# Kernel tuning notes

Measured on AMD Instinct MI355X. Metric: run time of the kernel, lower is better.

Reference implementation:

```python
"""One inference step of a 2-layer hybrid streaming encoder trunk (Hymba-style parallel head groups).

Each layer: x += W_out[ retention_group(n) || shortconv_group(n) ] with n = RMSNorm(x), where both
head groups read slices of ONE combined input projection of n; then x += SqReLU-MLP(RMSNorm(x)).
A final RMSNorm is applied. Retention is multi-scale per-head exponential decay (RetNet), computed in
its chunkwise-recurrent form (chunks of CHUNK frames, scan over chunks) with rotary q/k and a
per-head group norm + swish output gate. The short-conv group computes B * conv3(C * h) with a causal
depthwise width-3 convolution.

Inputs:
  x_prompt   (BATCH, SEQ, D_MODEL)            first SEQ frames of BATCH new streams, positions 0..SEQ-1
  x_sample   (DEC_BATCH, DEC_SEQ, D_MODEL)     next frames of running streams, positions PAST_LEN..PAST_LEN+DEC_SEQ-1
  state_ret  (DEPTH, DEC_BATCH, N_RET_HEADS, RET_HEAD_DIM, RET_HEAD_DIM)  retention state after PAST_LEN frames
  state_conv (DEPTH, DEC_BATCH, CONV_K-1, CONV_WIDTH)   last 2 conv-input rows (C*h) of the past
  weights (stacked over DEPTH where per-layer).
Returns tuple:
  (y_prompt         (BATCH, SEQ, D_MODEL),
   y_sample         (DEC_BATCH, DEC_SEQ, D_MODEL),
   new_ret_prompt   (DEPTH, BATCH, N_RET_HEADS, RET_HEAD_DIM, RET_HEAD_DIM),
   new_conv_prompt  (DEPTH, BATCH, CONV_K-1, CONV_WIDTH),
   new_ret_sample   (DEPTH, DEC_BATCH, N_RET_HEADS, RET_HEAD_DIM, RET_HEAD_DIM),
   new_conv_sample  (DEPTH, DEC_BATCH, CONV_K-1, CONV_WIDTH))
"""
import jax, jax.numpy as jnp
from jax import lax

D_MODEL = 1024
BATCH = 8
SEQ = 4096
DEPTH = 2
DEC_BATCH = 16
DEC_SEQ = 16
PAST_LEN = 2048

CHUNK = 64
MIX_WIDTH = D_MODEL
RET_WIDTH = MIX_WIDTH // 2
CONV_WIDTH = MIX_WIDTH - RET_WIDTH
N_RET_HEADS = 4
RET_HEAD_DIM = RET_WIDTH // N_RET_HEADS
CONV_K = 3
D_FF = 4 * D_MODEL
ROPE_BASE = 10000.0
RMS_EPS = 1e-6
GN_EPS = 1e-5
IN_COLS = 4 * RET_WIDTH + 3 * CONV_WIDTH
SPLITS = [RET_WIDTH, 2 * RET_WIDTH, 3 * RET_WIDTH, 4 * RET_WIDTH,
          4 * RET_WIDTH + CONV_WIDTH, 4 * RET_WIDTH + 2 * CONV_WIDTH]


def rms_norm(x, w):
    xf = x.astype(jnp.float32)
    y = xf * lax.rsqrt(jnp.mean(xf * xf, axis=-1, keepdims=True) + RMS_EPS)
    return (y * w.astype(jnp.float32)).astype(x.dtype)


def retention_log_decay():
    return jnp.log(1.0 - jnp.exp2(-5.0 - jnp.arange(N_RET_HEADS, dtype=jnp.float32)))


def rope(x, pos):
    half = RET_HEAD_DIM // 2
    inv = ROPE_BASE ** (-jnp.arange(half, dtype=jnp.float32) / half)
    ang = pos.astype(jnp.float32)[:, None] * inv[None, :]
    cos = jnp.cos(ang)[None, :, None, :]
    sin = jnp.sin(ang)[None, :, None, :]
    x1, x2 = x[..., :half], x[..., half:]
    return jnp.concatenate([x1 * cos - x2 * sin, x1 * sin + x2 * cos], axis=-1)


def retention_chunkwise(q, k, v, r0, chunk):
    """o_n = sum_{m<=n} gamma^(n-m) (q_n . k_m) v_m, via chunkwise recurrence.
    q, k, v (B, L, H, d) float32; r0 (B, H, d, d). Returns o (B, L, H, d), final state."""
    b, l, h, d = q.shape
    nc = l // chunk

    def to_chunks(t):
        return t.reshape(b, nc, chunk, h, d).transpose(1, 0, 3, 2, 4)

    lg = retention_log_decay()
    idx = jnp.arange(chunk, dtype=jnp.float32)
    diff = idx[:, None] - idx[None, :]
    causal = diff >= 0
    dmat = jnp.where(causal[None], jnp.exp(jnp.where(causal, diff, 0.0)[None] * lg[:, None, None]), 0.0)
    q_dec = jnp.exp((idx[None, :] + 1.0) * lg[:, None])
    k_dec = jnp.exp((chunk - 1.0 - idx[None, :]) * lg[:, None])
    chunk_dec = jnp.exp(chunk * lg)

    def step(r, qkv):
        qc, kc, vc = qkv
        s = jnp.einsum('bhnd,bhmd->bhnm', qc, kc) * dmat[None]
        o = (jnp.einsum('bhnm,bhmv->bhnv', s, vc)
             + jnp.einsum('bhnd,bhdv->bhnv', qc * q_dec[None, :, :, None], r))
        r = (r * chunk_dec[None, :, None, None]
             + jnp.einsum('bhmd,bhmv->bhdv', kc * k_dec[None, :, :, None], vc))
        return r, o

    r_final, o = lax.scan(step, r0, (to_chunks(q), to_chunks(k), to_chunks(v)))
    o = o.transpose(1, 0, 3, 2, 4).reshape(b, l, h, d)
    return o, r_final


def hybrid_layer(x, pos, r0, conv_buf, chunk, ln1_w, w_in, conv_w, ret_norm_w, w_out,
                 ln2_w, w_up, w_down):
    b, l, _ = x.shape
    n = rms_norm(x, ln1_w)
    proj = n @ w_in
    q, k, v, g, gate_b, gate_c, hc = jnp.split(proj, SPLITS, axis=-1)

    shp = (b, l, N_RET_HEADS, RET_HEAD_DIM)
    qf = rope(q.reshape(shp).astype(jnp.float32), pos)
    kf = rope(k.reshape(shp).astype(jnp.float32), pos) * (RET_HEAD_DIM ** -0.5)
    vf = v.reshape(shp).astype(jnp.float32)
    o, r_new = retention_chunkwise(qf, kf, vf, r0.astype(jnp.float32), chunk)
    mu = jnp.mean(o, axis=-1, keepdims=True)
    oc = o - mu
    o = oc * lax.rsqrt(jnp.mean(oc * oc, axis=-1, keepdims=True) + GN_EPS)
    o = o.reshape(b, l, RET_WIDTH) * ret_norm_w.astype(jnp.float32)
    ret_out = (jax.nn.silu(g.astype(jnp.float32)) * o).astype(x.dtype)

    u = gate_c * hc
    padded = jnp.concatenate([conv_buf.astype(u.dtype), u], axis=1)
    z = padded[:, 0:l] * conv_w[:, 0]
    for j in range(1, CONV_K):
        z = z + padded[:, j:j + l] * conv_w[:, j]
    conv_out = gate_b * z
    new_buf = padded[:, l:]

    x = x + jnp.concatenate([ret_out, conv_out], axis=-1) @ w_out

    h2 = rms_norm(x, ln2_w)
    x = x + jnp.square(jax.nn.relu(h2 @ w_up)) @ w_down
    return x, r_new, new_buf


def setup_inputs(seed: int = 0) -> dict:
    key = jax.random.key(seed)
    ks = jax.random.split(key, 13)
    f32 = jnp.float32
    nrm = jax.random.normal
    return {
        "x_prompt": nrm(ks[0], (BATCH, SEQ, D_MODEL), f32),
        "x_sample": nrm(ks[1], (DEC_BATCH, DEC_SEQ, D_MODEL), f32),
        "state_ret": 0.1 * nrm(ks[2], (DEPTH, DEC_BATCH, N_RET_HEADS, RET_HEAD_DIM, RET_HEAD_DIM), f32),
        "state_conv": nrm(ks[3], (DEPTH, DEC_BATCH, CONV_K - 1, CONV_WIDTH), f32),
        "ln1_w": 1.0 + 0.02 * nrm(ks[4], (DEPTH, D_MODEL), f32),
        "w_in": nrm(ks[5], (DEPTH, D_MODEL, IN_COLS), f32) * D_MODEL ** -0.5,
        "conv_w": nrm(ks[6], (DEPTH, CONV_WIDTH, CONV_K), f32) * CONV_K ** -0.5,
        "ret_norm_w": 1.0 + 0.02 * nrm(ks[7], (DEPTH, RET_WIDTH), f32),
        "w_out": nrm(ks[8], (DEPTH, MIX_WIDTH, D_MODEL), f32) * MIX_WIDTH ** -0.5,
        "ln2_w": 1.0 + 0.02 * nrm(ks[9], (DEPTH, D_MODEL), f32),
        "w_mlp_up": nrm(ks[10], (DEPTH, D_MODEL, D_FF), f32) * D_MODEL ** -0.5,
        "w_mlp_down": nrm(ks[11], (DEPTH, D_FF, D_MODEL), f32) * D_FF ** -0.5,
        "ln_f_w": 1.0 + 0.02 * nrm(ks[12], (D_MODEL,), f32),
    }


def reference(x_prompt, x_sample, state_ret, state_conv, ln1_w, w_in, conv_w, ret_norm_w,
              w_out, ln2_w, w_mlp_up, w_mlp_down, ln_f_w):
    b_p, l_p, _ = x_prompt.shape
    b_s, l_s, _ = x_sample.shape
    pos_p = jnp.arange(l_p)
    pos_s = PAST_LEN + jnp.arange(l_s)
    chunk_p = min(CHUNK, l_p)
    chunk_s = l_s

    xp, xs = x_prompt, x_sample
    ret_p, conv_p, ret_s, conv_s = [], [], [], []
    for i in range(DEPTH):
        r0_p = jnp.zeros((b_p, N_RET_HEADS, RET_HEAD_DIM, RET_HEAD_DIM), jnp.float32)
        buf0_p = jnp.zeros((b_p, CONV_K - 1, CONV_WIDTH), x_prompt.dtype)
        xp, rp, bp = hybrid_layer(xp, pos_p, r0_p, buf0_p, chunk_p, ln1_w[i], w_in[i], conv_w[i],
                                  ret_norm_w[i], w_out[i], ln2_w[i], w_mlp_up[i], w_mlp_down[i])
        xs, rs, bs = hybrid_layer(xs, pos_s, state_ret[i], state_conv[i], chunk_s, ln1_w[i], w_in[i],
                                  conv_w[i], ret_norm_w[i], w_out[i], ln2_w[i], w_mlp_up[i],
                                  w_mlp_down[i])
        ret_p.append(rp)
        conv_p.append(bp)
        ret_s.append(rs)
        conv_s.append(bs)

    y_prompt = rms_norm(xp, ln_f_w)
    y_sample = rms_norm(xs, ln_f_w)
    new_ret_prompt = jnp.stack(ret_p).astype(state_ret.dtype)
    new_conv_prompt = jnp.stack(conv_p).astype(state_conv.dtype)
    new_ret_sample = jnp.stack(ret_s).astype(state_ret.dtype)
    new_conv_sample = jnp.stack(conv_s).astype(state_conv.dtype)
    return (y_prompt, y_sample, new_ret_prompt, new_conv_prompt, new_ret_sample, new_conv_sample)
```

## Files before the change

### kernel.hip

```cpp
#include <hip/hip_runtime.h>
#include <hip/hip_cooperative_groups.h>
#include <cstdio>
#include <cstdint>
namespace cg = cooperative_groups;
namespace pg8 {
#define PG8_LAS __attribute__((address_space(3)))
typedef unsigned short bf16_t;
typedef short bf16x8 __attribute__((ext_vector_type(8)));
typedef float f32x4 __attribute__((ext_vector_type(4)));
typedef unsigned u32x4 __attribute__((ext_vector_type(4)));
constexpr int BM = 256, BK = 64, HALF = 128, HTB = HALF * BK * 2  , STAGE_BYTES = 8 * HTB, NXCD = 8, WGM = 8;

__host__ __device__ __forceinline__ int lds_byte(int r, int c) { const int st = (r >> 4) * 2 + (c >> 5), rr = r & 15, cc = c & 31, ob = rr * 64 + cc * 2; return st * 1024 + (ob ^ (((ob >> 9) & 1) << 5)); }
__host__ __device__ __forceinline__ void stage_rc(int b, int& R, int& C) { const int st = b / 1024, sb = b % 1024, swz = sb ^ (((sb >> 9) & 1) << 5); R = (st >> 1) * 16 + swz / 64; C = (st & 1) * 32 + (swz % 64) / 2; }
__host__ __device__ __forceinline__ int perm32(int rho) { const int n = rho >> 4, i = rho & 15; return 8 * (i >> 2) + 4 * n + (i & 3); }

struct Unit { int pm, pn, idx; };
struct Gemm { const bf16_t* A; const bf16_t* Bt; int M, N, K, Kloop; };

struct StaticOrder {
    int nM, nN, nwg, G, c;
    __host__ __device__ __forceinline__ void init(int M, int N, int G_, int c_) { nM = M / BM; nN = N / BM; nwg = nM * nN; G = G_; c = c_; }
    __host__ __device__ __forceinline__ void map(int L, int& pm, int& pn) const {
        int wgid = L; { const int q = nwg / NXCD, r = nwg % NXCD, xcd = wgid % NXCD, off = wgid / NXCD; wgid = (xcd < r ? xcd * (q + 1) : r * (q + 1) + (xcd - r) * q) + off; }
// ... 288 lines not shown
            PG8_WAIT_V(8); PG8_WAIT_L(0); PG8_BAR; PG8_MMA(0, 0, At, B0); PG8_MMA(0, 1, At, B1); PG8_BAR; PG8_SCHED;
            PG8_LDA(At, 1, 1); PG8_STAGE(PG8_SB(1, 0), b3, voffB); PG8_STAGE(PG8_SB(1, 1), b3 + hstep, voffB); PG8_STAGE(PG8_SA(1, 0), a3, voffA);
            PG8_WAIT_V(8); PG8_WAIT_L(0); PG8_BAR; PG8_MMA(1, 0, At, B0); PG8_MMA(1, 1, At, B1); PG8_BAR; PG8_SCHED;
            } else {
            PG8_LDB(B0, 0, 0); PG8_SCHED; PG8_LDA(At, 0, 0); PG8_STAGE(PG8_SA(1, 1), a1 + hstep, voffA);
            PG8_WAIT_L(8); PG8_BAR; PG8_WAIT_L(0); PG8_MMA(0, 0, At, B0); PG8_BAR; PG8_SCHED;
            PG8_LDB(B1, 0, 1); PG8_STAGE(PG8_SB(0, 0), b2, voffB);
            PG8_BAR; PG8_WAIT_L(0); PG8_MMA(0, 1, At, B1); PG8_BAR;
            PG8_LDA(At, 0, 1); PG8_STAGE(PG8_SA(0, 0), a2, voffA);
            PG8_BAR; PG8_WAIT_L(0); PG8_MMA(1, 0, At, B0); PG8_BAR; PG8_SCHED;
            PG8_STAGE(PG8_SB(0, 1), b2 + hstep, voffB);
            PG8_WAIT_V(6); PG8_BAR; PG8_MMA(1, 1, At, B1); PG8_BAR;
            PG8_LDB(B0, 1, 0); PG8_SCHED; PG8_LDA(At, 1, 0); PG8_STAGE(PG8_SA(0, 1), a2 + hstep, voffA);
            PG8_WAIT_L(8); PG8_BAR; PG8_WAIT_L(0); PG8_MMA(0, 0, At, B0); PG8_BAR; PG8_SCHED;
            PG8_LDB(B1, 1, 1); PG8_STAGE(PG8_SB(1, 0), b3, voffB);
            PG8_BAR; PG8_WAIT_L(0); PG8_MMA(0, 1, At, B1); PG8_BAR;
            PG8_LDA(At, 1, 1); PG8_STAGE(PG8_SA(1, 0), a3, voffA);
            PG8_BAR; PG8_WAIT_L(0); PG8_MMA(1, 0, At, B0); PG8_BAR; PG8_SCHED;
            PG8_STAGE(PG8_SB(1, 1), b3 + hstep, voffB);
            PG8_WAIT_V(6); PG8_BAR; PG8_MMA(1, 1, At, B1); PG8_BAR;
            }
        }
        if constexpr (ALIGN_EPI) { if (wr == 0) PG8_BAR; }
        if constexpr (!Epi::AFTER_DRAIN) { E(acc, cur, wr, wc, fr, fq); S.done(cur); }
        if (!has_next) break;
#pragma unroll
        for (int a = 0; a < 2; ++a)
#pragma unroll
            for (int b = 0; b < 2; ++b)
#pragma unroll
                for (int m = 0; m < 4; ++m)
#pragma unroll
                    for (int n = 0; n < 2; ++n) acc[a][b][m][n] = (f32x4){0.f, 0.f, 0.f, 0.f};
        cur = nxt; cA = nA; cB = nB; ++ui;
        if constexpr (ALIGN_EPI) { if (wr == 1) PG8_BAR; }
    }
    PG8_WAIT_V(0);
    if constexpr (!ALIGN_EPI) { if (wr == 0) PG8_BAR; }
    PG8_BAR;
    if constexpr (Epi::AFTER_DRAIN) { E.fused(acc, cur, wr, wc, fr, fq, lds, wid, lane); S.done(cur); }
#undef PG8_SA
#undef PG8_SB
#undef PG8_STAGE
#undef PG8_LDA
#undef PG8_LDB
#undef PG8_MMA
#undef PG8_WAIT_V
#undef PG8_WAIT_L
#undef PG8_BAR
#undef PG8_SCHED
}
}
#define LAS __attribute__((address_space(3)))
#define XB_TMO      128
#define XB_XCNT(j)  (256  + 64 * (j))
#define XB_XSUB(j)  (1280 + 64 * (j))
#define XB_XGEN(j)  (2304 + 64 * (j))
#define XB_TOP      3328
#define XB_TOPGEN   3392
#define XCD_BAR_WORDS 3456
#define XB_SPIN_CAP (1u << 18)

__device__ __forceinline__ unsigned xb_ld(unsigned* p)              { return __hip_atomic_load(p, __ATOMIC_RELAXED, __HIP_MEMORY_SCOPE_AGENT); }
__device__ __forceinline__ unsigned xb_add(unsigned* p, unsigned v) { return __hip_atomic_fetch_add(p, v, __ATOMIC_RELAXED, __HIP_MEMORY_SCOPE_AGENT); }
__device__ __forceinline__ unsigned xb_xcc_id() { return (unsigned)__builtin_amdgcn_s_getreg((3 << 11) | 20) & 0xFu; }
#define XB_SPIN(cond, bar) do { unsigned _sp = 0; while (cond) { __builtin_amdgcn_s_sleep(1); \
    if ((++_sp & 255u) == 0u) { if (xb_ld(&(bar)[XB_TMO])) break; if (_sp > XB_SPIN_CAP) { atomicAdd(&(bar)[XB_TMO], 1u); break; } } } } while (0)

struct XcdBarrier {
    unsigned* bar; unsigned x;
    volatile LAS unsigned* st;
};

__device__ __forceinline__ XcdBarrier xcd_barrier_post(unsigned* bar, volatile LAS unsigned* st) {
    XcdBarrier b; b.bar = bar; b.x = xb_xcc_id(); b.st = st;
    if (threadIdx.x == 0) (void)xb_add(&bar[XB_XCNT(b.x)], 1u);
    return b;
}
__device__ __forceinline__ void xcd_barrier_complete(unsigned* bar, unsigned x, unsigned& nloc, unsigned& nx) {
    const unsigned G = gridDim.x * gridDim.y * gridDim.z;
    unsigned sum, cnt, mine, sp = 0u;
    for (;;) {
        sum = 0u; cnt = 0u; mine = 0u;
#pragma unroll
        for (unsigned j = 0; j < 16; ++j) { const unsigned c = xb_ld(&bar[XB_XCNT(j)]); sum += c; cnt += (c > 0u) ? 1u : 0u; mine = (j == x) ? c : mine; }
        if (sum == G) break;
        __builtin_amdgcn_s_sleep(1);
        if ((++sp & 255u) == 0u) { if (xb_ld(&bar[XB_TMO])) break; if (sp > XB_SPIN_CAP) { atomicAdd(&bar[XB_TMO], 1u); break; } }
    }
    nloc = mine > 0u ? mine : 1u; nx = cnt > 0u ? cnt : 1u;
}

__device__ __forceinline__ void xcd_barrier(const XcdBarrier& b) {
    asm volatile("s_waitcnt vmcnt(0)" ::: "memory");
    __syncthreads();
    if (threadIdx.x == 0) {
        unsigned* bar = b.bar;
        __builtin_amdgcn_s_waitcnt(0);
        unsigned nloc = b.st[0], nx = b.st[1];
        if (nloc == 0u) { xcd_barrier_complete(bar, b.x, nloc, nx); b.st[0] = nloc; b.st[1] = nx; }
        const unsigned old = xb_add(&bar[XB_XSUB(b.x)], 1u);
        const unsigned gen = old / nloc;
        if (old + 1u == (gen + 1u) * nloc) {
            __builtin_amdgcn_fence(__ATOMIC_RELEASE, "agent");
            asm volatile("s_waitcnt vmcnt(0)" ::: "memory");
            const unsigned og = xb_add(&bar[XB_TOP], 1u);
            const unsigned tg = og / nx;
            if (og + 1u == (tg + 1u) * nx) xb_add(&bar[XB_TOPGEN], 1u);
            else XB_SPIN(xb_ld(&bar[XB_TOPGEN]) == tg, bar);
            __builtin_amdgcn_fence(__ATOMIC_ACQUIRE, "agent");
            xb_add(&bar[XB_XGEN(b.x)], 1u);
            asm volatile("s_waitcnt vmcnt(0)" ::: "memory");
        } else {
            XB_SPIN(xb_ld(&bar[XB_XGEN(b.x)]) == gen, bar);
            __builtin_amdgcn_fence(__ATOMIC_ACQUIRE, "agent");
            asm volatile("s_waitcnt vmcnt(0)" ::: "memory");
        }
    }
    __syncthreads();
}

using pg8::bf16_t; using pg8::bf16x8; using pg8::f32x4; using pg8::u32x4;
using pg8::DM; using pg8::MP; using pg8::MS; using pg8::MT; using pg8::NIN; using pg8::DFF; using pg8::LDP; using pg8::SEQ; using pg8::DSEQ;
using pg8::NBATCH; using pg8::DBATCH; using pg8::DEPTH;
#define LAS __attribute__((address_space(3)))
typedef unsigned u32x2 __attribute__((ext_vector_type(2)));
typedef float f32x2 __attribute__((ext_vector_type(2)));

constexpr int NTHR = 512;
constexpr int LDS_BYTES = 147456;
constexpr size_t O_YP = 0, O_YS = (size_t)MP * DM, O_RETP = O_YS + (size_t)MS * DM, O_CONVP = O_RETP + (size_t)DEPTH * NBATCH * 4 * 16384,
                 O_RETS = O_CONVP + (size_t)DEPTH * NBATCH * 2 * 512, O_CONVS = O_RETS + (size_t)DEPTH * DBATCH * 4 * 16384;
constexpr size_t MiB = 1u << 20;
constexpr size_t WS_WIN = 0, WS_WOUT = 14 * MiB, WS_WUP = 18 * MiB, WS_WDN = 34 * MiB;
constexpr size_t WS_COS = 50 * MiB, WS_SIN = 51 * MiB, WS_SSP = 52 * MiB, WS_SSEG = 55 * MiB;
constexpr size_t WS_CTL = 54 * MiB + 512 * 1024;
constexpr int CTL_WORDS = 8192, CW_CNT = 4096;
constexpr size_t WS_PART = 400 * MiB;
constexpr size_t WS_XB = 71 * MiB;
constexpr size_t WS_PROJ = 136 * MiB;
constexpr size_t WS_MIX = WS_PROJ + (size_t)MT * LDP * 2;
constexpr size_t WS_H = WS_PROJ;
constexpr size_t WS_END = WS_MIX + (size_t)MT * DM * 2;
static_assert(WS_END <= WS_PART && WS_PART + 64 * MiB <= 512 * MiB && WS_XB + (size_t)MT * DM * 2 <= WS_PROJ && WS_END <= 512 * MiB && WS_H + (size_t)MT * DFF * 2 <= WS_END, "ws map");

__device__ __forceinline__ float bf2f(unsigned b) { return __uint_as_float(b << 16); }
__device__ __forceinline__ unsigned pk2(float lo, float hi) { return pg8::cvt_pk_bf16(lo, hi); }
__device__ __forceinline__ float ex2(float x) { return __builtin_amdgcn_exp2f(x); }
__device__ __forceinline__ f32x4 mma(const bf16x8 x, const bf16x8 y, const f32x4 c) { return __builtin_amdgcn_mfma_f32_16x16x32_bf16(x, y, c, 0, 0, 0); }
__device__ __forceinline__ bf16x8 frag(LAS unsigned char* base, int row, int stride, int kg, int kb) { return *(const LAS bf16x8*)(base + row * stride + 16 * kg + 64 * kb); }

constexpr int R_Q = 0, R_K = 17408, R_KT = 34816, R_VT = 53248, R_SP = 71680, R_RT = 80896, R_ST = 115712;
constexpr int SQ = 272, ST = 144;
__device__ __forceinline__ void ret_item(LAS unsigned char* lds, const bf16_t* proj, bf16_t* mix, int row0, int nchunks, int CL, int h, float lg2, bool full,
                                         int rinit, const float* rsrc, int nprefix, float* rdst, const float* gnw) {
    int tid_o = threadIdx.x; asm volatile("" : "+v"(tid_o));
    const int tid = tid_o, w = __builtin_amdgcn_readfirstlane(tid >> 6), lane = tid & 63, j = lane & 15, ig = lane >> 4;
    f32x4 R[8];
#pragma unroll
    for (int dt = 0; dt < 8; ++dt) {
#pragma unroll
        for (int t = 0; t < 4; ++t) {
            const int idx = (16 * dt + 4 * ig + t) * 128 + 16 * w + j;
            float v = 0.f;
            if (rinit == 2) v = rsrc[idx];
            else if (rinit == 1) { for (int s = 0; s < nprefix; ++s) v += rsrc[(size_t)s * 16384 + idx] * ex2(lg2 * 512.f * (float)(nprefix - 1 - s)); }
            R[dt][t] = v;
        }
    }
    if (full) {
#pragma unroll
        for (int dt = 0; dt < 8; ++dt) { u32x2 p; p.x = pk2(R[dt][0], R[dt][1]); p.y = pk2(R[dt][2], R[dt][3]); *(LAS u32x2*)(lds + R_RT + (16 * w + j) * SQ + (16 * dt + 4 * ig) * 2) = p; }
    }
    const float cdec = ex2(lg2 * (float)CL);
    const float kdec = ex2(lg2 * (float)(CL - 1 - lane));
    u32x4 qreg[2], kreg[2], vreg[2];
    const u32x4 zero4 = (u32x4){0u, 0u, 0u, 0u};
#define RET_LOAD(c) do { _Pragma("unroll") for (int it = 0; it < 2; ++it) { \
        const int qm = (tid + NTHR * it) >> 4, qd = (tid + NTHR * it) & 15, kd = w + 8 * it; \
        const bf16_t* rb = proj + (size_t)(row0 + (c) * 64) * LDP + h * 128; \
        qreg[it] = (full && qm < CL) ? *(const u32x4*)(rb + (size_t)qm * LDP + 8 * qd) : zero4; \
        kreg[it] = (lane < CL) ? *(const u32x4*)(rb + (size_t)lane * LDP + 512 + 8 * kd) : zero4; \
        vreg[it] = (lane < CL) ? *(const u32x4*)(rb + (size_t)lane * LDP + 1024 + 8 * kd) : zero4; } } while (0)
    RET_LOAD(0);
    for (int c = 0; c < nchunks; ++c) {
#pragma unroll
        for (int it = 0; it < 2; ++it) {
            const int qm = (tid + NTHR * it) >> 4, qd = (tid + NTHR * it) & 15, kd = w + 8 * it;
            if (full) { *(LAS u32x4*)(lds + R_Q + qm * SQ + 16 * qd) = qreg[it]; *(LAS u32x4*)(lds + R_K + lane * SQ + 16 * kd) = kreg[it]; }
#pragma unroll
            for (int e = 0; e < 4; ++e) {
                const unsigned kw = kreg[it][e], vw = vreg[it][e];
                const unsigned kp = pk2(bf2f(kw & 0xffffu) * kdec, bf2f(kw >> 16) * kdec);
                *(LAS unsigned short*)(lds + R_KT + (8 * kd + 2 * e) * ST + 2 * lane) = (unsigned short)(kp & 0xffffu);
                *(LAS unsigned short*)(lds + R_KT + (8 * kd + 2 * e + 1) * ST + 2 * lane) = (unsigned short)(kp >> 16);
                *(LAS unsigned short*)(lds + R_VT + (8 * kd + 2 * e) * ST + 2 * lane) = (unsigned short)(vw & 0xffffu);
                *(LAS unsigned short*)(lds + R_VT + (8 * kd + 2 * e + 1) * ST + 2 * lane) = (unsigned short)(vw >> 16);
            }
        }
        if (c + 1 < nchunks) RET_LOAD(c + 1);
        __syncthreads();
        f32x4 o[4];
        if (full) {
            const int mt = w & 3;
#pragma unroll
            for (int q2 = 0; q2 < 2; ++q2) {
                const int nt = 2 * (w >> 2) + q2;
                f32x4 s = (f32x4){0.f, 0.f, 0.f, 0.f};
#pragma unroll
                for (int kb = 0; kb < 4; ++kb) s = mma(frag(lds + R_K, 16 * mt + j, SQ, ig, kb), frag(lds + R_Q, 16 * nt + j, SQ, ig, kb), s);
                const int n = 16 * nt + j, m0 = 16 * mt + 4 * ig;
#pragma unroll
                for (int t = 0; t < 4; ++t) { const int df = n - (m0 + t); s[t] = df >= 0 ? s[t] * ex2(lg2 * (float)df) : 0.f; }
                u32x2 p; p.x = pk2(s[0], s[1]); p.y = pk2(s[2], s[3]);
                *(LAS u32x2*)(lds + R_SP + n * ST + m0 * 2) = p;
            }
            __syncthreads();
            bf16x8 rt[4], vt[2];
#pragma unroll
            for (int kb = 0; kb < 4; ++kb) rt[kb] = frag(lds + R_RT, 16 * w + j, SQ, ig, kb);
#pragma unroll
            for (int kb = 0; kb < 2; ++kb) vt[kb] = frag(lds + R_VT, 16 * w + j, ST, ig, kb);
#pragma unroll
            for (int nt = 0; nt < 4; ++nt) {
                f32x4 a = (f32x4){0.f, 0.f, 0.f, 0.f}, b = (f32x4){0.f, 0.f, 0.f, 0.f};
#pragma unroll
                for (int kb = 0; kb < 4; ++kb) a = mma(rt[kb], frag(lds + R_Q, 16 * nt + j, SQ, ig, kb), a);
#pragma unroll
                for (int kb = 0; kb < 2; ++kb) b = mma(vt[kb], frag(lds + R_SP, 16 * nt + j, ST, ig, kb), b);
                const float qd = ex2(lg2 * (float)(16 * nt + j + 1));
                o[nt] = b + a * qd;
                float s1 = (o[nt][0] + o[nt][1]) + (o[nt][2] + o[nt][3]);
                float s2 = (o[nt][0] * o[nt][0] + o[nt][1] * o[nt][1]) + (o[nt][2] * o[nt][2] + o[nt][3] * o[nt][3]);
                s1 += __shfl_xor(s1, 16); s1 += __shfl_xor(s1, 32); s2 += __shfl_xor(s2, 16); s2 += __shfl_xor(s2, 32);
                if (ig == 0) *(LAS f32x2*)(lds + R_ST + ((16 * nt + j) * 8 + w) * 8) = (f32x2){s1, s2};
            }
        }
        {
            bf16x8 vt[2];
#pragma unroll
            for (int kb = 0; kb < 2; ++kb) vt[kb] = frag(lds + R_VT, 16 * w + j, ST, ig, kb);
#pragma unroll
            for (int dt = 0; dt < 8; ++dt) {
                R[dt] = R[dt] * cdec;
#pragma unroll
                for (int kb = 0; kb < 2; ++kb) R[dt] = mma(frag(lds + R_KT, 16 * dt + j, ST, ig, kb), vt[kb], R[dt]);
            }
        }
        if (full && c + 1 < nchunks) {
#pragma unroll
            for (int dt = 0; dt < 8; ++dt) { u32x2 p; p.x = pk2(R[dt][0], R[dt][1]); p.y = pk2(R[dt][2], R[dt][3]); *(LAS u32x2*)(lds + R_RT + (16 * w + j) * SQ + (16 * dt + 4 * ig) * 2) = p; }
        }
        __syncthreads();
        if (full) {
            const f32x4 gw = *(const f32x4*)(gnw + h * 128 + 16 * w + 4 * ig);
#pragma unroll
            for (int nt = 0; nt < 4; ++nt) {
                const int n = 16 * nt + j;
                if (n < CL) {
                    const LAS f32x4* sp = (const LAS f32x4*)(lds + R_ST + n * 64);
                    const f32x4 p0 = sp[0], p1 = sp[1], p2 = sp[2], p3 = sp[3];
                    const float s1 = (p0[0] + p0[2]) + (p1[0] + p1[2]) + (p2[0] + p2[2]) + (p3[0] + p3[2]);
                    const float s2 = (p0[1] + p0[3]) + (p1[1] + p1[3]) + (p2[1] + p2[3]) + (p3[1] + p3[3]);
                    const float mean = s1 * (1.0f / 128.0f);
                    const float var = fmaxf(s2 * (1.0f / 128.0f) - mean * mean, 0.f);
                    const float rstd = __builtin_amdgcn_rsqf(var + pg8::GN_EPS);
                    const size_t row = (size_t)(row0 + c * 64 + n);
                    const u32x2 sg = *(const u32x2*)(proj + row * LDP + 1536 + h * 128 + 16 * w + 4 * ig);
                    const float g0 = bf2f(sg.x & 0xffffu), g1 = bf2f(sg.x >> 16), g2 = bf2f(sg.y & 0xffffu), g3 = bf2f(sg.y >> 16);
                    u32x2 p;
                    p.x = pk2((o[nt][0] - mean) * rstd * gw[0] * g0, (o[nt][1] - mean) * rstd * gw[1] * g1);
                    p.y = pk2((o[nt][2] - mean) * rstd * gw[2] * g2, (o[nt][3] - mean) * rstd * gw[3] * g3);
                    *(u32x2*)(mix + row * DM + h * 128 + 16 * w + 4 * ig) = p;
                }
            }
        }
    }
#undef RET_LOAD
    if (rdst) {
#pragma unroll
        for (int dt = 0; dt < 8; ++dt)
#pragma unroll
            for (int t = 0; t < 4; ++t) rdst[(16 * dt + 4 * ig + t) * 128 + 16 * w + j] = R[dt][t];
    }
    __syncthreads();
}
__device__ __forceinline__ float head_lg2(int h) { return h == 0 ? -0.04580368961312479f : h == 1 ? -0.02272007650008353f : h == 2 ? -0.011315313227834146f : -0.005646563141142063f; }

__device__ __forceinline__ void conv_phase(const bf16_t* proj, bf16_t* mix, const float* conv_w  , const float* sconv  , int bx_, int nthr) {
    int tid_o = threadIdx.x; asm volatile("" : "+v"(tid_o));
    const int gtid = bx_ * NTHR + tid_o;
    const int nitems = (MT / 16) * 64;
    for (int it = gtid; it < nitems; it += nthr) {
        const int co = it & 63, rb = it >> 6, r0 = rb * 16, c0 = co * 8;
        float w0[8], w1[8], w2[8], um2[8], um1[8];
#pragma unroll
        for (int e = 0; e < 8; ++e) { w0[e] = conv_w[(c0 + e) * 3 + 0]; w1[e] = conv_w[(c0 + e) * 3 + 1]; w2[e] = conv_w[(c0 + e) * 3 + 2]; }
        const bool seq_start = r0 < MP ? ((r0 & (SEQ - 1)) == 0) : true;
        if (seq_start) {
            if (r0 < MP) {
#pragma unroll
                for (int e = 0; e < 8; ++e) { um2[e] = 0.f; um1[e] = 0.f; }
            } else {
                const float* sb = sconv + (size_t)((r0 - MP) >> 4) * 1024 + c0;
#pragma unroll
                for (int e = 0; e < 8; ++e) { um2[e] = sb[e]; um1[e] = sb[512 + e]; }
            }
        } else {
            const u32x4 a = *(const u32x4*)(proj + (size_t)(r0 - 2) * LDP + 2560 + c0), b = *(const u32x4*)(proj + (size_t)(r0 - 1) * LDP + 2560 + c0);
#pragma unroll
            for (int e = 0; e < 4; ++e) { um2[2 * e] = bf2f(a[e] & 0xffffu); um2[2 * e + 1] = bf2f(a[e] >> 16); um1[2 * e] = bf2f(b[e] & 0xffffu); um1[2 * e + 1] = bf2f(b[e] >> 16); }
        }
#pragma unroll 4
        for (int i = 0; i < 16; ++i) {
            const size_t row = (size_t)(r0 + i);
            const u32x4 uu = *(const u32x4*)(proj + row * LDP + 2560 + c0), bb = *(const u32x4*)(proj + row * LDP + 2048 + c0);
            float res[8];
#pragma unroll
            for (int e = 0; e < 4; ++e) {
                const float u0 = bf2f(uu[e] & 0xffffu), u1 = bf2f(uu[e] >> 16), b0 = bf2f(bb[e] & 0xffffu), b1 = bf2f(bb[e] >> 16);
                res[2 * e] = b0 * (w0[2 * e] * um2[2 * e] + w1[2 * e] * um1[2 * e] + w2[2 * e] * u0);
                res[2 * e + 1] = b1 * (w0[2 * e + 1] * um2[2 * e + 1] + w1[2 * e + 1] * um1[2 * e + 1] + w2[2 * e + 1] * u1);
                um2[2 * e] = um1[2 * e]; um1[2 * e] = u0; um2[2 * e + 1] = um1[2 * e + 1]; um1[2 * e + 1] = u1;
            }
            u32x4 o; o.x = pk2(res[0], res[1]); o.y = pk2(res[2], res[3]); o.z = pk2(res[4], res[5]); o.w = pk2(res[6], res[7]);
            *(u32x4*)(mix + row * DM + 512 + c0) = o;
        }
    }
}

__device__ __forceinline__ void conv_weight(const float* W, int K, int N, bf16_t* Wt, const float* ksc, int mode, int gtid, int nthr) {
    const int nitems = (K / 8) * N;
    for (int it = gtid; it < nitems; it += nthr) {
        const int ko = it / N, np = it - ko * N, k0 = ko * 8;
        int col = np; float cs = 1.f;
        if (mode == 1) {
            const int pn = np >> 8, bj = (np >> 7) & 1, t = np & 127;
            if (pn < 4) { col = (pn < 2 ? 0 : 512) + 128 * (2 * (pn & 1) + (t >> 6)) + 64 * bj + (t & 63); if (pn >= 2) cs = 0.08838834764831845f; }
            else if (pn >= 10) col = (bj ? 3072 : 2560) + 128 * (pn - 10) + t;
        }
        float v[8];
#pragma unroll
        for (int e = 0; e < 8; ++e) v[e] = W[(size_t)(k0 + e) * N + col] * (ksc ? ksc[k0 + e] : 1.f) * cs;
        u32x4 o; o.x = pk2(v[0], v[1]); o.y = pk2(v[2], v[3]); o.z = pk2(v[4], v[5]); o.w = pk2(v[6], v[7]);
        *(u32x4*)(Wt + (size_t)np * K + k0) = o;
    }
}
__device__ __forceinline__ float wave_sum(float v) {
#pragma unroll
    for (int o = 1; o < 64; o <<= 1) v += __shfl_xor(v, o);
    return v;
}

struct Args { const float* in[13]; float* out; unsigned char* ws; };

__global__ void __launch_bounds__(NTHR, 2) hymba_fwd(Args args) {
    extern __shared__ __attribute__((aligned(16))) unsigned char lds_raw[];
    LAS unsigned char* lds = (LAS unsigned char*)lds_raw;
    cg::grid_group grid = cg::this_grid();
    const int tid = threadIdx.x, lane = tid & 63, wave = __builtin_amdgcn_readfirstlane(tid >> 6);
    const int G = gridDim.x, bx = blockIdx.x;
    const int gtid = bx * NTHR + tid, nthr = G * NTHR, gw = bx * 8 + wave, ngw = G * 8;
    unsigned char* ws = args.ws;
    const float* x_prompt = args.in[0]; const float* x_sample = args.in[1]; const float* state_ret = args.in[2]; const float* state_conv = args.in[3];
    const float* ln1_w = args.in[4]; const float* w_in = args.in[5]; const float* conv_w = args.in[6]; const float* ret_norm_w = args.in[7];
    const float* w_out = args.in[8]; const float* ln2_w = args.in[9]; const float* w_up = args.in[10]; const float* w_dn = args.in[11]; const float* ln_f_w = args.in[12];
    float* out = args.out;
    bf16_t* WtIn = (bf16_t*)(ws + WS_WIN); bf16_t* WtOut = (bf16_t*)(ws + WS_WOUT); bf16_t* WtUp = (bf16_t*)(ws + WS_WUP); bf16_t* WtDn = (bf16_t*)(ws + WS_WDN);
    float* ssp = (float*)(ws + WS_SSP); float* sseg = (float*)(ws + WS_SSEG);
    bf16_t* xb = (bf16_t*)(ws + WS_XB); bf16_t* proj = (bf16_t*)(ws + WS_PROJ); bf16_t* mix = (bf16_t*)(ws + WS_MIX); bf16_t* Hb = (bf16_t*)(ws + WS_H);
    unsigned* ctl = (unsigned*)(ws + WS_CTL); float* part = (float*)(ws + WS_PART);
    volatile LAS unsigned* MISC = (volatile LAS unsigned*)(lds + 131072 + 512);
    if (tid < 64) MISC[tid] = 0u;
    if (bx == 0) { for (int i = tid; i < CTL_WORDS; i += NTHR) ctl[i] = 0u; }
    __syncthreads();
    int kslice = 256; asm volatile("" : "+s"(kslice));
    LAS float* rbuf = (LAS float*)(lds + 131072 + 1024);
    float* X = out;

#pragma unroll 1
    for (int l = 0; l < DEPTH; ++l) {
        conv_weight(w_in + (size_t)l * DM * NIN, DM, NIN, WtIn + (size_t)l * NIN * DM, ln1_w + l * DM, 1, gtid, nthr);
        conv_weight(w_out + (size_t)l * DM * DM, DM, DM, WtOut + (size_t)l * DM * DM, nullptr, 0, gtid, nthr);
        conv_weight(w_up + (size_t)l * DM * DFF, DM, DFF, WtUp + (size_t)l * DFF * DM, ln2_w + l * DM, 0, gtid, nthr);
        conv_weight(w_dn + (size_t)l * DFF * DM, DFF, DM, WtDn + (size_t)l * DM * DFF, nullptr, 0, gtid, nthr);
    }
    for (int r = gw; r < MT; r += ngw) {
        const float* xr = r < MP ? x_prompt + (size_t)r * DM : x_sample + (size_t)(r - MP) * DM;
        float s = 0.f;
#pragma unroll
        for (int q = 0; q < 4; ++q) {
            const f32x4 v = *(const f32x4*)(xr + 256 * q + 4 * lane);
            u32x2 p; p.x = pk2(v[0], v[1]); p.y = pk2(v[2], v[3]);
            *(u32x2*)(xb + (size_t)r * DM + 256 * q + 4 * lane) = p;
            s += (v[0] * v[0] + v[1] * v[1]) + (v[2] * v[2] + v[3] * v[3]);
        }
        s = wave_sum(s);
        if (lane < 16) ssp[(size_t)r * 16 + lane] = lane == 0 ? s : 0.f;
    }
    grid.sync();
    XcdBarrier bar = xcd_barrier_post(ctl, MISC + 8);

#pragma unroll 1
    for (int l = 0; l < DEPTH; ++l) {
        {
            const bf16_t* Bw = WtIn + (size_t)l * NIN * DM;
            pg8::EpiIn E{proj, rbuf, out + O_CONVP + (size_t)l * NBATCH * 1024, out + O_CONVS + (size_t)l * DBATCH * 1024};
            { pg8::Gemm g{xb, Bw, MP, NIN, DM, DM}; pg8::StaticOrder S; S.init(MP, NIN, G, bx); pg8::rstd_prepass(rbuf, ssp, S); pg8::gemm_phase<pg8::EpiIn, pg8::StaticOrder, true, true>(lds, g, S, E); }
#pragma unroll 1
            for (int s = 0; s < DM / 256; ++s) {
                pg8::Gemm g{xb + s * 256, Bw + s * 256, MT, NIN, DM, kslice}; pg8::SliceOrder S{s * (NIN / 256), NIN / 256, bx}; pg8::rstd_prepass(rbuf, ssp, S);
                pg8::SplitEpi<pg8::EpiIn> E2{E, part, ctl + CW_CNT + (l * 4 + 0) * 128, s, DM / 256};
                pg8::gemm_phase<pg8::SplitEpi<pg8::EpiIn>, pg8::SliceOrder, false, true>(lds, g, S, E2);
            }
        }
        xcd_barrier(bar);
        for (int it = bx; it < 288; it += G) {
            if (it < 224) {
                const int b = it / 28, rem = it - b * 28, h = rem / 7, sg = rem - h * 7;
                ret_item(lds, proj, mix, b * SEQ + sg * 512, 8, 64, h, head_lg2(h), false, 0, nullptr, 0, sseg + (size_t)((b * 4 + h) * 8 + sg) * 16384, nullptr);
            } else {
                const int si = it - 224, b = si >> 2, h = si & 3;
                ret_item(lds, proj, mix, MP + b * DSEQ, 1, DSEQ, h, head_lg2(h), true, 2, state_ret + (size_t)((l * DBATCH + b) * 4 + h) * 16384, 0,
                         out + O_RETS + (size_t)((l * DBATCH + b) * 4 + h) * 16384, ret_norm_w + l * 512);
            }
        }
        conv_phase(proj, mix, conv_w + (size_t)l * 512 * 3, state_conv + (size_t)l * DBATCH * 1024, bx, nthr);
        xcd_barrier(bar);
        for (int it = bx; it < 256; it += G) {
            const int b = it >> 5, h = (it >> 3) & 3, sg = it & 7;
            ret_item(lds, proj, mix, b * SEQ + sg * 512, 8, 64, h, head_lg2(h), true, sg > 0 ? 1 : 0, sseg + (size_t)((b * 4 + h) * 8) * 16384, sg,
                     sg == 7 ? out + O_RETP + (size_t)((l * NBATCH + b) * 4 + h) * 16384 : nullptr, ret_norm_w + l * 512);
        }
        xcd_barrier(bar);
        {
            const bf16_t* Bw = WtOut + (size_t)l * DM * DM;
            pg8::EpiRes E{l == 0 ? x_prompt : X, l == 0 ? x_sample : X + (size_t)MP * DM, X, xb, ssp};
            { pg8::Gemm g{mix, Bw, MP, DM, DM, DM}; pg8::StaticOrder S; S.init(MP, DM, G, bx); pg8::gemm_phase<pg8::EpiRes, pg8::StaticOrder, true, true>(lds, g, S, E); }
#pragma unroll 1
            for (int s = 0; s < DM / 256; ++s) {
                pg8::Gemm g{mix + s * 256, Bw + s * 256, MT, DM, DM, kslice}; pg8::SliceOrder S{s * (DM / 256), DM / 256, bx};
                pg8::SplitEpi<pg8::EpiRes> E2{E, part, ctl + CW_CNT + (l * 4 + 1) * 128, s, DM / 256};
                pg8::gemm_phase<pg8::SplitEpi<pg8::EpiRes>, pg8::SliceOrder, false, true>(lds, g, S, E2);
            }
        }
        xcd_barrier(bar);
        {
            const bf16_t* Bw = WtUp + (size_t)l * DFF * DM;
            pg8::EpiUp E{Hb, rbuf};
            { pg8::Gemm g{xb, Bw, MP, DFF, DM, DM}; pg8::StaticOrder S; S.init(MP, DFF, G, bx); pg8::rstd_prepass(rbuf, ssp, S); pg8::gemm_phase<pg8::EpiUp, pg8::StaticOrder, true, true>(lds, g, S, E); }
#pragma unroll 1
            for (int s = 0; s < DM / 256; ++s) {
                pg8::Gemm g{xb + s * 256, Bw + s * 256, MT, DFF, DM, kslice}; pg8::SliceOrder S{s * (DFF / 256), DFF / 256, bx}; pg8::rstd_prepass(rbuf, ssp, S);
                pg8::SplitEpi<pg8::EpiUp> E2{E, part, ctl + CW_CNT + (l * 4 + 2) * 128, s, DM / 256};
                pg8::gemm_phase<pg8::SplitEpi<pg8::EpiUp>, pg8::SliceOrder, false, true>(lds, g, S, E2);
            }
        }
        xcd_barrier(bar);
        {
            const bf16_t* Bw = WtDn + (size_t)l * DM * DFF;
            pg8::EpiRes E{X, X + (size_t)MP * DM, X, xb, ssp};
            { pg8::Gemm g{Hb, Bw, MP, DM, DFF, DFF}; pg8::StaticOrder S; S.init(MP, DM, G, bx); pg8::gemm_phase<pg8::EpiRes, pg8::StaticOrder, true, true>(lds, g, S, E); }
#pragma unroll 1
            for (int s = 0; s < 4; ++s) {
                pg8::Gemm g{Hb + s * 1024, Bw + s * 1024, MT, DM, DFF, 4 * kslice}; pg8::SliceOrder S{s * (DM / 256), DM / 256, bx};
                pg8::SplitEpi<pg8::EpiRes> E2{E, part, ctl + CW_CNT + (l * 4 + 3) * 128, s, 4};
                pg8::gemm_phase<pg8::SplitEpi<pg8::EpiRes>, pg8::SliceOrder, false, true>(lds, g, S, E2);
            }
        }
        xcd_barrier(bar);
    }
    int tid2 = threadIdx.x; asm volatile("" : "+v"(tid2));
    const int lane2 = tid2 & 63, gw2 = bx * 8 + __builtin_amdgcn_readfirstlane(tid2 >> 6);
    for (int r = gw2; r < MT; r += ngw) {
        const float rs = pg8::row_rstd(ssp, r);
        float* xr = X + (size_t)r * DM;
#pragma unroll
        for (int q = 0; q < 4; ++q) {
            const f32x4 v = *(const f32x4*)(xr + 256 * q + 4 * lane2), wv = *(const f32x4*)(ln_f_w + 256 * q + 4 * lane2);
            *(f32x4*)(xr + 256 * q + 4 * lane2) = v * rs * wv;
        }
    }
}

extern "C" void kernel_launch(void* const* d_in, const int* in_sizes, int n_in, void* d_out, int out_size, void* d_ws, size_t ws_size, hipStream_t stream) {
    static int grid = 0;
    if (grid == 0) {
        int dev = 0, cus = 0, per_cu = 0;
        if (n_in != 13 || ws_size < WS_END) { fprintf(stderr, "kernel_launch: unexpected n_in %d / ws_size %zu (need %zu)\n", n_in, ws_size, (size_t)WS_END); grid = -1; return; }
        hipGetDevice(&dev);
        hipDeviceGetAttribute(&cus, hipDeviceAttributeMultiprocessorCount, dev);
        hipFuncSetAttribute((const void*)hymba_fwd, hipFuncAttributeMaxDynamicSharedMemorySize, LDS_BYTES);
        hipOccupancyMaxActiveBlocksPerMultiprocessor(&per_cu, (const void*)hymba_fwd, NTHR, LDS_BYTES);
        if (per_cu < 1) { fprintf(stderr, "kernel_launch: occupancy query says %d blocks/CU\n", per_cu); per_cu = 1; }
        (void)hipGetLastError();
        grid = cus;
    }
    if (grid < 0) return;
    Args a{};
    for (int i = 0; i < 13; ++i) a.in[i] = (const float*)d_in[i];
    a.out = (float*)d_out; a.ws = (unsigned char*)d_ws;
    void* kargs[] = {&a};
    hipError_t e = hipLaunchCooperativeKernel((const void*)hymba_fwd, dim3(grid), dim3(NTHR), kargs, LDS_BYTES, stream);
    if (e != hipSuccess) fprintf(stderr, "cooperative launch failed: %s (grid %d)\n", hipGetErrorString(e), grid);
}
```

Baseline: 2.548 ms.

## Batch LDS fragment loads before MFMAs, prefetch gate, lighter barriers in retention

The retention item now loads all Q/S and K^T LDS fragments into registers before issuing the MFMA chains, so the matrix instructions run back to back instead of interleaved with LDS reads. The gate values are loaded from global memory early, before the barrier, and the later load is dropped. __syncthreads is replaced by an LDS-only wait plus s_barrier so pending global loads are not drained. The prefix-state combine loop is restructured, and the work distribution for G==256 is changed so the blocks with the 32 decode items are the ones that run them. This raises register pressure and could cut occupancy.

```diff
diff --git a/kernel.hip b/kernel.hip
--- a/kernel.hip
+++ b/kernel.hip
@@ -464,20 +464,28 @@
 
 constexpr int R_Q = 0, R_K = 17408, R_KT = 34816, R_VT = 53248, R_SP = 71680, R_RT = 80896, R_ST = 115712;
 constexpr int SQ = 272, ST = 144;
+#define LDS_BAR() do { asm volatile("s_waitcnt lgkmcnt(0)" ::: "memory"); __builtin_amdgcn_s_barrier(); asm volatile("" ::: "memory"); } while (0)
 __device__ __forceinline__ void ret_item(LAS unsigned char* lds, const bf16_t* proj, bf16_t* mix, int row0, int nchunks, int CL, int h, float lg2, bool full,
                                          int rinit, const float* rsrc, int nprefix, float* rdst, const float* gnw) {
     int tid_o = threadIdx.x; asm volatile("" : "+v"(tid_o));
     const int tid = tid_o, w = __builtin_amdgcn_readfirstlane(tid >> 6), lane = tid & 63, j = lane & 15, ig = lane >> 4;
     f32x4 R[8];
 #pragma unroll
-    for (int dt = 0; dt < 8; ++dt) {
-#pragma unroll
-        for (int t = 0; t < 4; ++t) {
-            const int idx = (16 * dt + 4 * ig + t) * 128 + 16 * w + j;
-            float v = 0.f;
-            if (rinit == 2) v = rsrc[idx];
-            else if (rinit == 1) { for (int s = 0; s < nprefix; ++s) v += rsrc[(size_t)s * 16384 + idx] * ex2(lg2 * 512.f * (float)(nprefix - 1 - s)); }
-            R[dt][t] = v;
+    for (int dt = 0; dt < 8; ++dt) R[dt] = (f32x4){0.f, 0.f, 0.f, 0.f};
+    if (rinit == 2) {
+#pragma unroll
+        for (int dt = 0; dt < 8; ++dt)
+#pragma unroll
+            for (int t = 0; t < 4; ++t) R[dt][t] = rsrc[(16 * dt + 4 * ig + t) * 128 + 16 * w + j];
+    } else if (rinit == 1) {
+#pragma unroll 1
+        for (int s = 0; s < nprefix; ++s) {
+            const float sc = ex2(lg2 * 512.f * (float)(nprefix - 1 - s));
+            const float* rp = rsrc + (size_t)s * 16384 + 16 * w + j;
+#pragma unroll
+            for (int dt = 0; dt < 8; ++dt)
+#pragma unroll
+                for (int t = 0; t < 4; ++t) R[dt][t] += rp[(16 * dt + 4 * ig + t) * 128] * sc;
         }
     }
     if (full) {
@@ -511,7 +519,15 @@
             }
         }
         if (c + 1 < nchunks) RET_LOAD(c + 1);
-        __syncthreads();
+        u32x2 sgr[4];
+        if (full) {
+#pragma unroll
+            for (int nt = 0; nt < 4; ++nt) {
+                const int n = 16 * nt + j;
+                sgr[nt] = n < CL ? *(const u32x2*)(proj + (size_t)(row0 + c * 64 + n) * LDP + 1536 + h * 128 + 16 * w + 4 * ig) : (u32x2){0u, 0u};
+            }
+        }
+        LDS_BAR();
         f32x4 o[4];
         if (full) {
             const int mt = w & 3;
@@ -527,21 +543,34 @@
                 u32x2 p; p.x = pk2(s[0], s[1]); p.y = pk2(s[2], s[3]);
                 *(LAS u32x2*)(lds + R_SP + n * ST + m0 * 2) = p;
             }
-            __syncthreads();
-            bf16x8 rt[4], vt[2];
+            LDS_BAR();
+            bf16x8 rt[4], vt[2], qf[4][4], sf[4][2];
 #pragma unroll
             for (int kb = 0; kb < 4; ++kb) rt[kb] = frag(lds + R_RT, 16 * w + j, SQ, ig, kb);
 #pragma unroll
             for (int kb = 0; kb < 2; ++kb) vt[kb] = frag(lds + R_VT, 16 * w + j, ST, ig, kb);
 #pragma unroll
             for (int nt = 0; nt < 4; ++nt) {
-                f32x4 a = (f32x4){0.f, 0.f, 0.f, 0.f}, b = (f32x4){0.f, 0.f, 0.f, 0.f};
-#pragma unroll
-                for (int kb = 0; kb < 4; ++kb) a = mma(rt[kb], frag(lds + R_Q, 16 * nt + j, SQ, ig, kb), a);
-#pragma unroll
-                for (int kb = 0; kb < 2; ++kb) b = mma(vt[kb], frag(lds + R_SP, 16 * nt + j, ST, ig, kb), b);
+#pragma unroll
+                for (int kb = 0; kb < 4; ++kb) qf[nt][kb] = frag(lds + R_Q, 16 * nt + j, SQ, ig, kb);
+#pragma unroll
+                for (int kb = 0; kb < 2; ++kb) sf[nt][kb] = frag(lds + R_SP, 16 * nt + j, ST, ig, kb);
+            }
+            f32x4 a[4], b[4];
+#pragma unroll
+            for (int nt = 0; nt < 4; ++nt) { a[nt] = (f32x4){0.f, 0.f, 0.f, 0.f}; b[nt] = (f32x4){0.f, 0.f, 0.f, 0.f}; }
+#pragma unroll
+            for (int kb = 0; kb < 4; ++kb)
+#pragma unroll
+                for (int nt = 0; nt < 4; ++nt) a[nt] = mma(rt[kb], qf[nt][kb], a[nt]);
+#pragma unroll
+            for (int kb = 0; kb < 2; ++kb)
+#pragma unroll
+                for (int nt = 0; nt < 4; ++nt) b[nt] = mma(vt[kb], sf[nt][kb], b[nt]);
+#pragma unroll
+            for (int nt = 0; nt < 4; ++nt) {
                 const float qd = ex2(lg2 * (float)(16 * nt + j + 1));
-                o[nt] = b + a * qd;
+                o[nt] = b[nt] + a[nt] * qd;
                 float s1 = (o[nt][0] + o[nt][1]) + (o[nt][2] + o[nt][3]);
                 float s2 = (o[nt][0] * o[nt][0] + o[nt][1] * o[nt][1]) + (o[nt][2] * o[nt][2] + o[nt][3] * o[nt][3]);
                 s1 += __shfl_xor(s1, 16); s1 += __shfl_xor(s1, 32); s2 += __shfl_xor(s2, 16); s2 += __shfl_xor(s2, 32);
@@ -549,21 +578,25 @@
             }
         }
         {
-            bf16x8 vt[2];
+            bf16x8 vt[2], kt[8][2];
 #pragma unroll
             for (int kb = 0; kb < 2; ++kb) vt[kb] = frag(lds + R_VT, 16 * w + j, ST, ig, kb);
 #pragma unroll
-            for (int dt = 0; dt < 8; ++dt) {
-                R[dt] = R[dt] * cdec;
-#pragma unroll
-                for (int kb = 0; kb < 2; ++kb) R[dt] = mma(frag(lds + R_KT, 16 * dt + j, ST, ig, kb), vt[kb], R[dt]);
-            }
+            for (int dt = 0; dt < 8; ++dt)
+#pragma unroll
+                for (int kb = 0; kb < 2; ++kb) kt[dt][kb] = frag(lds + R_KT, 16 * dt + j, ST, ig, kb);
+#pragma unroll
+            for (int dt = 0; dt < 8; ++dt) R[dt] = R[dt] * cdec;
+#pragma unroll
+            for (int kb = 0; kb < 2; ++kb)
+#pragma unroll
+                for (int dt = 0; dt < 8; ++dt) R[dt] = mma(kt[dt][kb], vt[kb], R[dt]);
         }
         if (full && c + 1 < nchunks) {
 #pragma unroll
             for (int dt = 0; dt < 8; ++dt) { u32x2 p; p.x = pk2(R[dt][0], R[dt][1]); p.y = pk2(R[dt][2], R[dt][3]); *(LAS u32x2*)(lds + R_RT + (16 * w + j) * SQ + (16 * dt + 4 * ig) * 2) = p; }
         }
-        __syncthreads();
+        LDS_BAR();
         if (full) {
             const f32x4 gw = *(const f32x4*)(gnw + h * 128 + 16 * w + 4 * ig);
 #pragma unroll
@@ -578,7 +611,7 @@
                     const float var = fmaxf(s2 * (1.0f / 128.0f) - mean * mean, 0.f);
                     const float rstd = __builtin_amdgcn_rsqf(var + pg8::GN_EPS);
                     const size_t row = (size_t)(row0 + c * 64 + n);
-                    const u32x2 sg = *(const u32x2*)(proj + row * LDP + 1536 + h * 128 + 16 * w + 4 * ig);
+                    const u32x2 sg = sgr[nt];
                     const float g0 = bf2f(sg.x & 0xffffu), g1 = bf2f(sg.x >> 16), g2 = bf2f(sg.y & 0xffffu), g3 = bf2f(sg.y >> 16);
                     u32x2 p;
                     p.x = pk2((o[nt][0] - mean) * rstd * gw[0] * g0, (o[nt][1] - mean) * rstd * gw[1] * g1);
@@ -595,7 +628,7 @@
 #pragma unroll
             for (int t = 0; t < 4; ++t) rdst[(16 * dt + 4 * ig + t) * 128 + 16 * w + j] = R[dt][t];
     }
-    __syncthreads();
+    LDS_BAR();
 }
 __device__ __forceinline__ float head_lg2(int h) { return h == 0 ? -0.04580368961312479f : h == 1 ? -0.02272007650008353f : h == 2 ? -0.011315313227834146f : -0.005646563141142063f; }
 
@@ -727,7 +760,10 @@
             }
         }
         xcd_barrier(bar);
-        for (int it = bx; it < 288; it += G) {
+        for (int k2 = 0; ; ++k2) {
+            int it;
+            if (G == 256) { if (k2 == 0) it = bx; else if (k2 == 1 && bx >= 224) it = bx + 32; else break; }
+            else { it = bx + k2 * G; if (it >= 288) break; }
             if (it < 224) {
                 const int b = it / 28, rem = it - b * 28, h = rem / 7, sg = rem - h * 7;
                 ret_item(lds, proj, mix, b * SEQ + sg * 512, 8, 64, h, head_lg2(h), false, 0, nullptr, 0, sseg + (size_t)((b * 4 + h) * 8 + sg) * 16384, nullptr);
```

Result: faster. 2.485 ms (-2.5%).
